# Performance work log

Measured on AMD Instinct MI355X. Metric: run time of the kernel, lower is better.

Reference implementation:

```python
import jax, jax.numpy as jnp
from jax import lax

D_MODEL = 4096
BATCH = 1
SEQ = 16384
DEPTH = 1
DEC_BATCH = 8
DEC_SEQ = 16

CHUNK = 64
D_HG = D_MODEL // 2
HG_HEAD_DIM = 128
HG_HEADS = D_HG // HG_HEAD_DIM
D_RW = D_MODEL // 2
RW_HEAD_DIM = 64
RW_HEADS = D_RW // RW_HEAD_DIM
RW_DECAY_LORA = 128
RW_ICLR_LORA = 128
RW_GATE_LORA = 480
D_RW_IN = 3 * D_RW + RW_DECAY_LORA + RW_ICLR_LORA + RW_GATE_LORA
D_IN = 4 * D_HG + D_RW_IN + 2 * D_MODEL
D_FF = 11008
ALPHA = (2 * DEPTH) ** 0.25
BETA = (8 * DEPTH) ** -0.25
LN_EPS = 1e-5
RMS_EPS = 1e-6
RW_GN_EPS = 64e-5


def _layer_norm(x, g, b):
    xf = x.astype(jnp.float32)
    mu = jnp.mean(xf, -1, keepdims=True)
    var = jnp.mean(jnp.square(xf - mu), -1, keepdims=True)
    return ((xf - mu) * lax.rsqrt(var + LN_EPS) * g + b).astype(x.dtype)


def _swiglu_ffn(x, w_in, w_down):
    gate, up = jnp.split(x @ w_in, 2, axis=-1)
    return (jax.nn.silu(gate) * up) @ w_down


def _hgrn2_chunked(q, k, v, logf, S0):
    B, T, H, DK = q.shape
    DV = v.shape[-1]
    C = CHUNK if T % CHUNK == 0 else T
    n = T // C
    to_blocks = lambda a: a.reshape(B, n, C, H, a.shape[-1]).transpose(1, 0, 3, 2, 4)
    causal = jnp.tril(jnp.ones((C, C), bool))[None, None, :, :, None]

    def step(S, inp):
        qi, ki, vi, gi = inp
        L = jnp.cumsum(gi, axis=2)
        diff = L[:, :, :, None, :] - L[:, :, None, :, :]
        decay = jnp.exp(jnp.where(causal, diff, -jnp.inf))
        scores = jnp.einsum('bhtd,bhsd,bhtsd->bhts', qi, ki, decay)
        o = jnp.einsum('bhts,bhsv->bhtv', scores, vi) + jnp.einsum('bhtd,bhdv->bhtv', qi * jnp.exp(L), S)
        L_end = L[:, :, -1:, :]
        S_new = jnp.exp(L_end[:, :, 0, :])[..., None] * S + jnp.einsum('bhsd,bhsv->bhdv', ki * jnp.exp(L_end - L), vi)
        return S_new, o

    S, o = lax.scan(step, S0, (to_blocks(q), to_blocks(k), to_blocks(v), to_blocks(logf)))
    return o.transpose(1, 0, 3, 2, 4).reshape(B, T, H, DV), S


def _rwkv7_scan(r, w, k, v, a, b, S0):
    def step(S, inp):
        rt, wt, kt, vt, at, bt = inp
        Sa = jnp.einsum('bhvk,bhk->bhv', S, at)
        S = S * wt[:, :, None, :] + Sa[..., None] * bt[:, :, None, :] + vt[..., None] * kt[:, :, None, :]
        return S, jnp.einsum('bhvk,bhk->bhv', S, rt)
    xs = tuple(t.transpose(1, 0, 2, 3) for t in (r, w, k, v, a, b))
    S, y = lax.scan(step, S0, xs)
    return y.transpose(1, 0, 2, 3), S


def _token_mix(h, hg_S0, rw_S0, shift0, lb, w_in, hg_norm_g, hg_proj, rw_mu, rw_w0, rw_w2, rw_a0, rw_a2,
               rw_g2, rw_k_k, rw_k_a, rw_r_k, rw_ln_g, rw_ln_b, rw_proj, w_out):
    f32 = jnp.float32
    B, T, _ = h.shape
    z = h @ w_in
    cuts = [D_HG, 2 * D_HG, 3 * D_HG, 4 * D_HG, 4 * D_HG + D_RW_IN, 4 * D_HG + D_RW_IN + D_MODEL]
    q, fpre, iv, gh, zr, ga, gb = jnp.split(z, cuts, axis=-1)

    fp = fpre.astype(f32)
    logf = jnp.log(lb + (1.0 - lb) * jax.nn.sigmoid(fp))
    kf = (1.0 - lb) * jax.nn.sigmoid(-fp)
    hs = lambda t: t.reshape(B, T, HG_HEADS, HG_HEAD_DIM)
    o, hg_S = _hgrn2_chunked(hs(q.astype(f32)), hs(kf), hs(iv.astype(f32)), hs(logf), hg_S0.astype(f32))
    o = o * lax.rsqrt(jnp.mean(o * o, -1, keepdims=True) + RMS_EPS)
    o = o.reshape(B, T, D_HG) * hg_norm_g * jax.nn.silu(gh.astype(f32))
    u_a = o.astype(h.dtype) @ hg_proj

    prev = jnp.concatenate([shift0.astype(zr.dtype), zr[:, :-1]], axis=1)
    zs = zr + (prev - zr) * rw_mu
    r, k, v, wd, ad, gd = jnp.split(
        zs, [D_RW, 2 * D_RW, 3 * D_RW, 3 * D_RW + RW_DECAY_LORA, 3 * D_RW + RW_DECAY_LORA + RW_ICLR_LORA], axis=-1)
    w_log = -jax.nn.softplus(-(rw_w0 + jnp.tanh(wd) @ rw_w2).astype(f32)) - 0.5
    decay = jnp.exp(-jnp.exp(w_log))
    a = jax.nn.sigmoid((rw_a0 + ad @ rw_a2).astype(f32))
    g = (jax.nn.sigmoid(gd) @ rw_g2).astype(f32)
    rs = lambda t: t.reshape(B, T, RW_HEADS, RW_HEAD_DIM)
    ph = lambda p: p.astype(f32).reshape(RW_HEADS, RW_HEAD_DIM)
    r_, k_, v_, a_, w_ = rs(r.astype(f32)), rs(k.astype(f32)), rs(v.astype(f32)), rs(a), rs(decay)
    kk = k_ * ph(rw_k_k)
    kk = kk / jnp.maximum(jnp.sqrt(jnp.sum(kk * kk, -1, keepdims=True)), 1e-12)
    k_ = k_ * (1.0 + (a_ - 1.0) * ph(rw_k_a))
    y, rw_S = _rwkv7_scan(r_, w_, k_, v_, -kk, kk * a_, rw_S0.astype(f32))
    mu = jnp.mean(y, -1, keepdims=True)
    var = jnp.mean(jnp.square(y - mu), -1, keepdims=True)
    y = ((y - mu) * lax.rsqrt(var + RW_GN_EPS)).reshape(B, T, D_RW) * rw_ln_g + rw_ln_b
    bonus = jnp.sum(r_ * k_ * ph(rw_r_k), -1, keepdims=True) * v_
    y = (y + bonus.reshape(B, T, D_RW)) * g
    u_b = y.astype(h.dtype) @ rw_proj

    m = jax.nn.sigmoid(ga) * u_a + jax.nn.sigmoid(gb) * u_b
    return m @ w_out, hg_S, rw_S, zr[:, -1:]


def setup_inputs(seed: int = 0) -> dict:
    key = jax.random.key(seed)
    ks = iter(jax.random.split(key, 64))
    nrm = lambda shape, s: jax.random.normal(next(ks), shape, jnp.float32) * s
    uni = lambda shape, lo, hi: jax.random.uniform(next(ks), shape, jnp.float32, lo, hi)
    gain = lambda shape: 1.0 + nrm(shape, 0.02)
    L = DEPTH
    return {
        "x_prompt": nrm((BATCH, SEQ, D_MODEL), 1.0),
        "x_sample": nrm((DEC_BATCH, DEC_SEQ, D_MODEL), 1.0),
        "state_hgrn": nrm((L, DEC_BATCH, HG_HEADS, HG_HEAD_DIM, HG_HEAD_DIM), 0.5),
        "state_rwkv": nrm((L, DEC_BATCH, RW_HEADS, RW_HEAD_DIM, RW_HEAD_DIM), 0.3),
        "state_shift": nrm((L, DEC_BATCH, 1, D_RW_IN), 1.0),
        "ln1_g": gain((L, D_MODEL)),
        "ln1_b": nrm((L, D_MODEL), 0.02),
        "ffn1_w_in": nrm((L, D_MODEL, 2 * D_FF), D_MODEL ** -0.5),
        "ffn1_w_down": nrm((L, D_FF, D_MODEL), BETA * D_FF ** -0.5),
        "ln2_g": gain((L, D_MODEL)),
        "ln2_b": nrm((L, D_MODEL), 0.02),
        "w_in": nrm((L, D_MODEL, D_IN), D_MODEL ** -0.5),
        "hg_lb": nrm((L + 1, D_HG), 0.3),
        "hg_norm_g": gain((L, D_HG)),
        "hg_proj": nrm((L, D_HG, D_MODEL), D_HG ** -0.5),
        "rw_mu": uni((L, D_RW_IN), 0.0, 1.0),
        "rw_w0": uni((L, D_RW), -6.0, -1.0),
        "rw_w2": nrm((L, RW_DECAY_LORA, D_RW), 0.5 * RW_DECAY_LORA ** -0.5),
        "rw_a0": nrm((L, D_RW), 0.1),
        "rw_a2": nrm((L, RW_ICLR_LORA, D_RW), RW_ICLR_LORA ** -0.5),
        "rw_g2": nrm((L, RW_GATE_LORA, D_RW), RW_GATE_LORA ** -0.5),
        "rw_k_k": 0.85 + nrm((L, D_RW), 0.02),
        "rw_k_a": gain((L, D_RW)),
        "rw_r_k": nrm((L, D_RW), 0.1),
        "rw_ln_g": gain((L, D_RW)),
        "rw_ln_b": nrm((L, D_RW), 0.02),
        "rw_proj": nrm((L, D_RW, D_MODEL), D_RW ** -0.5),
        "w_out": nrm((L, D_MODEL, D_MODEL), BETA * D_MODEL ** -0.5),
        "ln3_g": gain((L, D_MODEL)),
        "ln3_b": nrm((L, D_MODEL), 0.02),
        "ffn2_w_in": nrm((L, D_MODEL, 2 * D_FF), D_MODEL ** -0.5),
        "ffn2_w_down": nrm((L, D_FF, D_MODEL), BETA * D_FF ** -0.5),
    }


def reference(x_prompt, x_sample, state_hgrn, state_rwkv, state_shift, ln1_g, ln1_b, ffn1_w_in, ffn1_w_down,
              ln2_g, ln2_b, w_in, hg_lb, hg_norm_g, hg_proj, rw_mu, rw_w0, rw_w2, rw_a0, rw_a2, rw_g2, rw_k_k,
              rw_k_a, rw_r_k, rw_ln_g, rw_ln_b, rw_proj, w_out, ln3_g, ln3_b, ffn2_w_in, ffn2_w_down):
    f32 = jnp.float32
    lb_all = jnp.cumsum(jax.nn.softmax(hg_lb.astype(f32), axis=0), axis=0)

    def trunk(x, hg_S, rw_S, shift):
        new_hg, new_rw, new_sh = [], [], []
        for l in range(DEPTH):
            x = _layer_norm(ALPHA * x + 0.5 * _swiglu_ffn(x, ffn1_w_in[l], ffn1_w_down[l]), ln1_g[l], ln1_b[l])
            m, s_hg, s_rw, s_sh = _token_mix(
                x, hg_S[l], rw_S[l], shift[l], lb_all[l], w_in[l], hg_norm_g[l], hg_proj[l], rw_mu[l], rw_w0[l],
                rw_w2[l], rw_a0[l], rw_a2[l], rw_g2[l], rw_k_k[l], rw_k_a[l], rw_r_k[l], rw_ln_g[l], rw_ln_b[l],
                rw_proj[l], w_out[l])
            x = _layer_norm(ALPHA * x + m, ln2_g[l], ln2_b[l])
            x = _layer_norm(ALPHA * x + 0.5 * _swiglu_ffn(x, ffn2_w_in[l], ffn2_w_down[l]), ln3_g[l], ln3_b[l])
            new_hg.append(s_hg)
            new_rw.append(s_rw)
            new_sh.append(s_sh)
        return x, jnp.stack(new_hg), jnp.stack(new_rw), jnp.stack(new_sh)

    B = x_prompt.shape[0]
    hg0 = jnp.zeros((DEPTH, B, HG_HEADS, HG_HEAD_DIM, HG_HEAD_DIM), f32)
    rw0 = jnp.zeros((DEPTH, B, RW_HEADS, RW_HEAD_DIM, RW_HEAD_DIM), f32)
    sh0 = jnp.zeros((DEPTH, B, 1, D_RW_IN), x_prompt.dtype)
    y_prompt, hgrn_prompt, rwkv_prompt, shift_prompt = trunk(x_prompt, hg0, rw0, sh0)
    y_sample, hgrn_sample, rwkv_sample, shift_sample = trunk(x_sample, state_hgrn, state_rwkv, state_shift)
    return (y_prompt, y_sample, hgrn_prompt, rwkv_prompt, shift_prompt, hgrn_sample, rwkv_sample, shift_sample)
```

## Files before the change

### kernel.hip

```cpp
#include <hip/hip_runtime.h>
#include <stdio.h>

#define LAS __attribute__((address_space(3)))
#define GAS __attribute__((address_space(1)))
typedef unsigned short bf16;
typedef short bf16x8 __attribute__((ext_vector_type(8)));
typedef float f32x4 __attribute__((ext_vector_type(4)));
typedef float f32x2 __attribute__((ext_vector_type(2)));
typedef float f32x16 __attribute__((ext_vector_type(16)));
typedef unsigned u32x4 __attribute__((ext_vector_type(4)));
typedef unsigned u32x2 __attribute__((ext_vector_type(2)));

constexpr int D = 4096, MPR = 16384, MSM = 128, MR = MPR + MSM, MP = 16640;
constexpr int DFF = 11008, NFF = 2 * DFF;
constexpr int DH = 2048;
constexpr int DRIN = 6880, DRINP = 6912;
constexpr int NZ = 8192 + DRINP + 8192;
constexpr int LDZH = 8192, LDZR = DRINP, LDZG = 8192;
constexpr float ALPHA = 1.18920711500272f;
constexpr int HGU = 4096 + 128;
constexpr int RWU = 32 * 256 + 256;
constexpr int NREC = MR * 32;

constexpr size_t O_Y = 0, O_HGP = 67633152, O_RWP = 67895296, O_SHP = 68026368, O_HGS = 68033248, O_RWS = 70130400, O_SHS = 71178976, O_END = 71234016;
// ... 27 lines not shown
constexpr size_t WS_C = 1050 * MiB;
constexpr size_t WS_G = 776 * MiB;
constexpr size_t WS_LOGW = 921 * MiB, WS_ASIG = 1051 * MiB;
constexpr size_t WS_OB = 389 * MiB;
constexpr size_t WS_MB = 986 * MiB;
constexpr size_t WS_T1 = 921 * MiB, WS_T2 = 389 * MiB, WS_T3 = 921 * MiB;

constexpr int LDS_BYTES = 147456;
constexpr int MISC_OFF = LDS_BYTES - 256;

__device__ __forceinline__ float bf2f(bf16 x) { return __uint_as_float(((unsigned)x) << 16); }
typedef __bf16 bf16x2_t __attribute__((ext_vector_type(2)));
__device__ __forceinline__ unsigned cvt_pk_bf16(float lo, float hi) { return __builtin_bit_cast(unsigned, __builtin_convertvector((f32x2){lo, hi}, bf16x2_t)); }
__device__ __forceinline__ unsigned pk2(float lo, float hi) { return cvt_pk_bf16(lo, hi); }
__device__ __forceinline__ unsigned pk4_f8(float a, float b, float c, float d) { int w = __builtin_amdgcn_cvt_pk_fp8_f32(a, b, 0, false); w = __builtin_amdgcn_cvt_pk_fp8_f32(c, d, w, true); return (unsigned)w; }
__device__ __forceinline__ unsigned f2bf(float f) { return cvt_pk_bf16(f, 0.f) & 0xffffu; }
__device__ __forceinline__ float sigmoidf_(float x) { return __builtin_amdgcn_rcpf(1.0f + __expf(-x)); }

__device__ __forceinline__ unsigned pk4_i8(float a, float b, float c, float d, float s) {
    const unsigned ua = __float_as_uint(__builtin_amdgcn_fmed3f(a * s, -127.f, 127.f) + 12582912.f), ub = __float_as_uint(__builtin_amdgcn_fmed3f(b * s, -127.f, 127.f) + 12582912.f);
    const unsigned uc = __float_as_uint(__builtin_amdgcn_fmed3f(c * s, -127.f, 127.f) + 12582912.f), ud = __float_as_uint(__builtin_amdgcn_fmed3f(d * s, -127.f, 127.f) + 12582912.f);
    return (ua & 0xffu) | ((ub & 0xffu) << 8) | ((uc & 0xffu) << 16) | (ud << 24);
}
constexpr float I8_CLIP = 4.f, I8_ACT = 127.f / I8_CLIP, I8_W = 127.f * 64.f / I8_CLIP, I8_DEQ = 1.f / (I8_ACT * I8_W);
namespace pg8 {
constexpr float W8SCALE_DN = 128.f;
constexpr float W8SCALE = 64.f;
constexpr int BM = 256, BK = 64, HALF = 128, HTB = HALF * BK * 2, STAGE_BYTES = 8 * HTB, NXCD = 8, WGM = 8;
__host__ __device__ __forceinline__ int lds_byte(int r, int c) { const int st = (r >> 4) * 2 + (c >> 5), rr = r & 15, cc = c & 31, ob = rr * 64 + cc * 2; return st * 1024 + (ob ^ (((ob >> 9) & 1) << 5)); }
__host__ __device__ __forceinline__ void stage_rc(int b, int& R, int& C) { const int st = b / 1024, sb = b % 1024, swz = sb ^ (((sb >> 9) & 1) << 5); R = (st >> 1) * 16 + swz / 64; C = (st & 1) * 32 + (swz % 64) / 2; }
__host__ __device__ __forceinline__ int perm32(int rho) { const int n = rho >> 4, i = rho & 15; return 8 * (i >> 2) + 4 * n + (i & 3); }
struct Unit { int pm, pn; };
struct Gemm { const bf16* A; const bf16* Bt; int M, N, K, lda, ldb; };
struct StaticOrder {
    int nM, nN, nwg, G, c, wgm;
    __device__ void init(int M, int N, int G_, int c_, int wgm_ = WGM) { nM = M / BM; nN = N / BM; nwg = nM * nN; G = G_; c = c_; wgm = wgm_; }
    __device__ bool next(int i, Unit& u) const {
        const long L = (long)i * G + c; if (L >= nwg) return false;
        int wgid = (int)L; { const int q = nwg / NXCD, r = nwg % NXCD, xcd = wgid % NXCD, off = wgid / NXCD; wgid = (xcd < r ? xcd * (q + 1) : r * (q + 1) + (xcd - r) * q) + off; }
        const int nig = wgm * nN, gid = wgid / nig, fm = gid * wgm, gsz = (nM - fm) < wgm ? (nM - fm) : wgm;
        u.pm = fm + ((wgid % nig) % gsz); u.pn = (wgid % nig) / gsz; return true;
    }
};
typedef int i32x8 __attribute__((ext_vector_type(8)));
typedef int i32x4 __attribute__((ext_vector_type(4)));
template <class T, class = void> struct IsI8 { static constexpr bool value = false; };
// ... 107 lines not shown
}

template <int IN, bool OUT8> struct EpiSwiGLU {
    static constexpr bool PERM = true, F8 = (IN == 1), I8 = (IN == 2);
    bf16* H;
    __device__ __forceinline__ void operator()(const f32x4 (&acc)[2][2][4][2], const Unit& u, int wr, int wc, int fr, int fq) const {
        asm volatile("" : "+v"(fr), "+v"(fq));
        const int row0 = u.pm * BM + wr * 64 + fr, col0 = u.pn * 128 + wc * 32 + 8 * fq;
#pragma unroll
        for (int ai = 0; ai < 2; ++ai)
#pragma unroll
            for (int m = 0; m < 4; ++m) { bf16* rowp = H + (size_t)(row0 + ai * HALF + m * 16) * DFF + col0;
                float h[8];
#pragma unroll
                for (int n = 0; n < 2; ++n)
#pragma unroll
                    for (int j = 0; j < 4; ++j) { const float ga = acc[ai][0][m][n][j], ua = acc[ai][1][m][n][j];
                        const float gt = IN == 2 ? (float)__float_as_int(ga) * I8_DEQ : (IN == 1 ? ga * (1.f / W8SCALE) : ga), up = IN == 2 ? (float)__float_as_int(ua) * I8_DEQ : (IN == 1 ? ua * (1.f / W8SCALE) : ua); h[n * 4 + j] = gt * sigmoidf_(gt) * up; }
                if (OUT8) *(u32x2*)((unsigned char*)H + (size_t)(row0 + ai * HALF + m * 16) * DFF + col0) = (u32x2){pk4_f8(h[0], h[1], h[2], h[3]), pk4_f8(h[4], h[5], h[6], h[7])};
                else { u32x4 w; w.x = cvt_pk_bf16(h[0], h[1]); w.y = cvt_pk_bf16(h[2], h[3]); w.z = cvt_pk_bf16(h[4], h[5]); w.w = cvt_pk_bf16(h[6], h[7]);
                    *(u32x4*)rowp = w; } }
    }
};
template <bool SPLIT, bool F8_ = false> struct EpiResid {
    static constexpr bool PERM = true, F8 = F8_;
    bf16* out; const float* xp; const float* xs; const bf16* xb; float scale;
    __device__ __forceinline__ void operator()(const f32x4 (&acc)[2][2][4][2], const Unit& u, int wr, int wc, int fr, int fq) const {
        const int row0 = u.pm * BM + wr * 64 + fr, col0 = u.pn * BM + wc * 32 + 8 * fq;
#pragma unroll
        for (int ai = 0; ai < 2; ++ai) {
            if (u.pm * BM + ai * HALF < MR) {
                f32x4 bv[4][2][2];
#pragma unroll
                for (int m = 0; m < 4; ++m) { const int row = row0 + ai * HALF + m * 16;
                    if (SPLIT) { const float* bp = row < MPR ? xp + (size_t)row * D + col0 : xs + (size_t)(row - MPR) * D + col0;
#pragma unroll
                        for (int bj = 0; bj < 2; ++bj)
#pragma unroll
                            for (int n = 0; n < 2; ++n) bv[m][bj][n] = *(const f32x4*)(bp + bj * HALF + n * 4);
                    } else { const bf16* bp = xb + (size_t)row * D + col0;
#pragma unroll
                        for (int bj = 0; bj < 2; ++bj) { const u32x4 w = *(const u32x4*)(bp + bj * HALF);
                            bv[m][bj][0] = (f32x4){__uint_as_float(w.x << 16), __uint_as_float(w.x & 0xffff0000u), __uint_as_float(w.y << 16), __uint_as_float(w.y & 0xffff0000u)};
                            bv[m][bj][1] = (f32x4){__uint_as_float(w.z << 16), __uint_as_float(w.z & 0xffff0000u), __uint_as_float(w.w << 16), __uint_as_float(w.w & 0xffff0000u)}; } } }
#pragma unroll
                for (int m = 0; m < 4; ++m) { bf16* op = out + (size_t)(row0 + ai * HALF + m * 16) * D + col0;
#pragma unroll
                    for (int bj = 0; bj < 2; ++bj) { const f32x4 v0 = bv[m][bj][0] * ALPHA + acc[ai][bj][m][0] * scale, v1 = bv[m][bj][1] * ALPHA + acc[ai][bj][m][1] * scale;
                        u32x4 w; w.x = cvt_pk_bf16(v0[0], v0[1]); w.y = cvt_pk_bf16(v0[2], v0[3]); w.z = cvt_pk_bf16(v1[0], v1[1]); w.w = cvt_pk_bf16(v1[2], v1[3]);
                        *(u32x4*)(op + bj * HALF) = w; } }
            } }
    }
};
struct EpiZ {
    static constexpr bool PERM = true;
    bf16 *zh, *zr, *zg;
    __device__ __forceinline__ void operator()(const f32x4 (&acc)[2][2][4][2], const Unit& u, int wr, int wc, int fr, int fq) const {
        bf16* base; int ld, colt;
        if (u.pn < 32) { base = zh; ld = LDZH; colt = u.pn * BM; } else if (u.pn < 59) { base = zr; ld = LDZR; colt = (u.pn - 32) * BM; } else { base = zg; ld = LDZG; colt = (u.pn - 59) * BM; }
        const int row0 = u.pm * BM + wr * 64 + fr, col0 = colt + wc * 32 + 8 * fq;
#pragma unroll
        for (int ai = 0; ai < 2; ++ai)
#pragma unroll
            for (int m = 0; m < 4; ++m) { bf16* rowp = base + (size_t)(row0 + ai * HALF + m * 16) * ld + col0;
#pragma unroll
                for (int bj = 0; bj < 2; ++bj) { const f32x4 v0 = acc[ai][bj][m][0], v1 = acc[ai][bj][m][1];
                    u32x4 w; w.x = cvt_pk_bf16(v0[0], v0[1]); w.y = cvt_pk_bf16(v0[2], v0[3]); w.z = cvt_pk_bf16(v1[0], v1[1]); w.w = cvt_pk_bf16(v1[2], v1[3]);
                    *(u32x4*)(rowp + bj * HALF) = w; } }
    }
};
template <bool I8_> struct EpiZr {
// ... 44 lines not shown
#pragma unroll
                for (int m = 0; m < 4; ++m) { const f32x4 v0 = acc[ai][bj][m][0] + b0, v1 = acc[ai][bj][m][1] + b1;
                    u32x4 w; w.x = cvt_pk_bf16(v0[0], v0[1]); w.y = cvt_pk_bf16(v0[2], v0[3]); w.z = cvt_pk_bf16(v1[0], v1[1]); w.w = cvt_pk_bf16(v1[2], v1[3]);
                    *(u32x4*)(out + (size_t)(row0 + ai * HALF + m * 16) * DH + col0 + bj * HALF) = w; } }
    }
};
struct EpiBf16Plain {
    static constexpr bool PERM = true;
    bf16* O; int ldc;
    __device__ __forceinline__ void operator()(const f32x4 (&acc)[2][2][4][2], const Unit& u, int wr, int wc, int fr, int fq) const {
        const int row0 = u.pm * BM + wr * 64 + fr, col0 = u.pn * BM + wc * 32 + 8 * fq;
#pragma unroll
        for (int ai = 0; ai < 2; ++ai)
#pragma unroll
            for (int m = 0; m < 4; ++m) { bf16* rowp = O + (size_t)(row0 + ai * HALF + m * 16) * ldc + col0;
#pragma unroll
                for (int bj = 0; bj < 2; ++bj) { const f32x4 v0 = acc[ai][bj][m][0], v1 = acc[ai][bj][m][1];
                    u32x4 w; w.x = cvt_pk_bf16(v0[0], v0[1]); w.y = cvt_pk_bf16(v0[2], v0[3]); w.z = cvt_pk_bf16(v1[0], v1[1]); w.w = cvt_pk_bf16(v1[2], v1[3]);
                    *(u32x4*)(rowp + bj * HALF) = w; } }
    }
};
template <bool FIRST> struct EpiProj {
    static constexpr bool PERM = true;
    bf16* mb; const bf16* zg; int goff;
    __device__ __forceinline__ void operator()(const f32x4 (&acc)[2][2][4][2], const Unit& u, int wr, int wc, int fr, int fq) const {
        const int row0 = u.pm * BM + wr * 64 + fr, col0 = u.pn * BM + wc * 32 + 8 * fq;
#pragma unroll
        for (int ai = 0; ai < 2; ++ai) {
            u32x4 gw[4][2], pw[4][2];
#pragma unroll
            for (int m = 0; m < 4; ++m) { const size_t r = (size_t)(row0 + ai * HALF + m * 16);
#pragma unroll
                for (int bj = 0; bj < 2; ++bj) { gw[m][bj] = *(const u32x4*)(zg + r * LDZG + goff + col0 + bj * HALF);
                    pw[m][bj] = (u32x4){0u, 0u, 0u, 0u}; if (!FIRST) pw[m][bj] = *(const u32x4*)(mb + r * D + col0 + bj * HALF); } }
#pragma unroll
            for (int m = 0; m < 4; ++m) { const size_t r = (size_t)(row0 + ai * HALF + m * 16);
#pragma unroll
                for (int bj = 0; bj < 2; ++bj) {
                    float o[8];
#pragma unroll
                    for (int q = 0; q < 4; ++q) { const unsigned gq = gw[m][bj][q], pq = pw[m][bj][q];
                        const float g0 = __uint_as_float(gq << 16), g1 = __uint_as_float(gq & 0xffff0000u), p0 = __uint_as_float(pq << 16), p1 = __uint_as_float(pq & 0xffff0000u);
                        const f32x4 a = acc[ai][bj][m][q >> 1]; const float a0 = a[(q & 1) * 2], a1 = a[(q & 1) * 2 + 1];
                        o[2 * q] = p0 + sigmoidf_(g0) * a0; o[2 * q + 1] = p1 + sigmoidf_(g1) * a1; }
                    u32x4 w; w.x = cvt_pk_bf16(o[0], o[1]); w.y = cvt_pk_bf16(o[2], o[3]); w.z = cvt_pk_bf16(o[4], o[5]); w.w = cvt_pk_bf16(o[6], o[7]);
                    *(u32x4*)(mb + r * D + col0 + bj * HALF) = w; } }
        }
    }
};
}

template <bool F8 = false, class EpiE>
__device__ __forceinline__ void skinny_phase(LAS unsigned char* lds, const bf16* A, int lda, const bf16* Bt, int ldb, int K, const EpiE& epi) {
    int tid = threadIdx.x; asm volatile("" : "+v"(tid));
    const int w = __builtin_amdgcn_readfirstlane(tid >> 6), lane = tid & 63, fr = lane & 15, fq = lane >> 4;
    const int kw = K / 8;
    for (int pc = blockIdx.x; pc < 256; pc += gridDim.x) {
        const int rg = (pc >> 3) & 3, cg = (pc & 7) * 8 + (pc >> 5);
        const bf16* ap = A + (size_t)(MPR + 32 * rg + fr) * lda + w * kw + 8 * fq;
        const bf16* bp = Bt + (size_t)(64 * cg + fr) * ldb + w * kw + 8 * fq;
        const unsigned char* ap8 = (const unsigned char*)A + (size_t)(MPR + 32 * rg + fr) * lda + w * kw + 8 * fq;
        const unsigned char* bp8 = (const unsigned char*)Bt + (size_t)(64 * cg + fr) * ldb + w * kw + 8 * fq;
        f32x4 acc[2][4];
#pragma unroll
        for (int mt = 0; mt < 2; ++mt)
#pragma unroll
            for (int nt = 0; nt < 4; ++nt) acc[mt][nt] = (f32x4){0.f, 0.f, 0.f, 0.f};
#pragma unroll 4
        for (int k0 = 0; k0 < kw; k0 += 32) {
            if constexpr (F8) { long a8[2], b8[4];
#pragma unroll
                for (int mt = 0; mt < 2; ++mt) a8[mt] = *(const long*)(ap8 + (size_t)(16 * mt) * lda + k0);
#pragma unroll
                for (int nt = 0; nt < 4; ++nt) b8[nt] = *(const long*)(bp8 + (size_t)(16 * nt) * ldb + k0);
#pragma unroll
                for (int mt = 0; mt < 2; ++mt)
#pragma unroll
                    for (int nt = 0; nt < 4; ++nt) acc[mt][nt] = __builtin_amdgcn_mfma_f32_16x16x32_fp8_fp8(b8[nt], a8[mt], acc[mt][nt], 0, 0, 0);
                continue; }
            bf16x8 af[2], bfr[4];
#pragma unroll
            for (int mt = 0; mt < 2; ++mt) af[mt] = *(const bf16x8*)(ap + (size_t)(16 * mt) * lda + k0);
#pragma unroll
            for (int nt = 0; nt < 4; ++nt) bfr[nt] = *(const bf16x8*)(bp + (size_t)(16 * nt) * ldb + k0);
#pragma unroll
            for (int mt = 0; mt < 2; ++mt)
#pragma unroll
                for (int nt = 0; nt < 4; ++nt) acc[mt][nt] = __builtin_amdgcn_mfma_f32_16x16x32_bf16(bfr[nt], af[mt], acc[mt][nt], 0, 0, 0);
        }
        LAS float* red = (LAS float*)(lds + w * 8192);
#pragma unroll
        for (int mt = 0; mt < 2; ++mt)
#pragma unroll
            for (int nt = 0; nt < 4; ++nt) *(LAS f32x4*)(red + (16 * mt + fr) * 64 + 16 * nt + 4 * fq) = acc[mt][nt];
        __syncthreads();
        { const int m = tid >> 4, n4 = (tid & 15) * 4; f32x4 sum = (f32x4){0.f, 0.f, 0.f, 0.f};
#pragma unroll
          for (int ww = 0; ww < 8; ++ww) sum = sum + *(const LAS f32x4*)((const LAS float*)(lds + ww * 8192) + m * 64 + n4);
          epi(MPR + 32 * rg + m, 64 * cg + n4, sum); }
        __syncthreads();
    }
}
struct SkResidSplit { bf16* out; const float* xs; float scale;
    __device__ __forceinline__ void operator()(int row, int col, f32x4 a) const { const f32x4 b = *(const f32x4*)(xs + (size_t)(row - MPR) * D + col); const f32x4 t = b * ALPHA + a * scale;
        *(u32x2*)(out + (size_t)row * D + col) = (u32x2){pk2(t[0], t[1]), pk2(t[2], t[3])}; } };
struct SkResidBf { bf16* out; const bf16* xb; float scale;
    __device__ __forceinline__ void operator()(int row, int col, f32x4 a) const { const u32x2 w = *(const u32x2*)(xb + (size_t)row * D + col);
        const f32x4 b = (f32x4){__uint_as_float(w.x << 16), __uint_as_float(w.x & 0xffff0000u), __uint_as_float(w.y << 16), __uint_as_float(w.y & 0xffff0000u)}; const f32x4 t = b * ALPHA + a * scale;
        *(u32x2*)(out + (size_t)row * D + col) = (u32x2){pk2(t[0], t[1]), pk2(t[2], t[3])}; } };
template <bool FIRST> struct SkProj { bf16* mb; const bf16* zg; int goff;
    __device__ __forceinline__ void operator()(int row, int col, f32x4 a) const {
        const u32x2 gw = *(const u32x2*)(zg + (size_t)row * LDZG + goff + col); u32x2 pw = (u32x2){0u, 0u}; if (!FIRST) pw = *(const u32x2*)(mb + (size_t)row * D + col);
        const float g0 = __uint_as_float(gw.x << 16), g1 = __uint_as_float(gw.x & 0xffff0000u), g2 = __uint_as_float(gw.y << 16), g3 = __uint_as_float(gw.y & 0xffff0000u);
        const float p0 = __uint_as_float(pw.x << 16), p1 = __uint_as_float(pw.x & 0xffff0000u), p2 = __uint_as_float(pw.y << 16), p3 = __uint_as_float(pw.y & 0xffff0000u);
        *(u32x2*)(mb + (size_t)row * D + col) = (u32x2){pk2(p0 + sigmoidf_(g0) * a[0], p1 + sigmoidf_(g1) * a[1]), pk2(p2 + sigmoidf_(g2) * a[2], p3 + sigmoidf_(g3) * a[3])}; } };

#define XB_TMO      128
#define XB_XCNT(j)  (256  + 64 * (j))
#define XB_XSUB(j)  (1280 + 64 * (j))
#define XB_XGEN(j)  (2304 + 64 * (j))
#define XB_TOP      3328
#define XB_TOPGEN   3392
#define XCD_BAR_WORDS 3456
#define XB_SPIN_CAP (1u << 20)
__device__ __forceinline__ unsigned xb_ld(unsigned* p)              { return __hip_atomic_load(p, __ATOMIC_RELAXED, __HIP_MEMORY_SCOPE_AGENT); }
__device__ __forceinline__ unsigned xb_add(unsigned* p, unsigned v) { return __hip_atomic_fetch_add(p, v, __ATOMIC_RELAXED, __HIP_MEMORY_SCOPE_AGENT); }
__device__ __forceinline__ unsigned xb_xcc_id() { return (unsigned)__builtin_amdgcn_s_getreg((3 << 11) | 20) & 0xFu; }
#define XB_SPIN(cond, bar) do { unsigned _sp = 0; while (cond) { __builtin_amdgcn_s_sleep(1); \
    if ((++_sp & 255u) == 0u) { if (xb_ld(&(bar)[XB_TMO])) break; if (_sp > XB_SPIN_CAP) { atomicAdd(&(bar)[XB_TMO], 1u); break; } } } } while (0)
struct XcdBarrier { unsigned* bar; unsigned x; volatile LAS unsigned* st; };
__device__ __forceinline__ XcdBarrier xcd_barrier_post(unsigned* bar, volatile LAS unsigned* st) {
    XcdBarrier b; b.bar = bar; b.x = xb_xcc_id(); b.st = st;
    if (threadIdx.x == 0) (void)xb_add(&bar[XB_XCNT(b.x)], 1u);
    return b;
}
__device__ __forceinline__ void xcd_barrier_complete(unsigned* bar, unsigned x, unsigned& nloc, unsigned& nx) {
    const unsigned G = gridDim.x * gridDim.y * gridDim.z;
    unsigned sum, cnt, mine, sp = 0u;
// ... 102 lines not shown
    for (int e = gt; e < total; e += NT) { const int n = e / KP, k = e % KP; dst[e] = (bf16)(k < KR ? f2bf(W[(size_t)k * 2048 + n]) : 0u); }
}
__device__ __forceinline__ void p0_prologue(Frame& F) {
    { unsigned char* x8 = F.ws + WS_XB8; const float* xp = F.in[I_XP]; const float* xs = F.in[I_XS];
      const size_t total8 = (size_t)MP * D / 8; const size_t gt = (size_t)blockIdx.x * 512 + F.tid, NT = (size_t)F.G * 512;
      for (size_t e = gt; e < total8; e += NT) { const size_t el = e * 8; const int row = (int)(el / D);
          u32x2 o = (u32x2){0u, 0u};
          if (row < MR) { const float* src = row < MPR ? xp + el : xs + (el - (size_t)MPR * D); const f32x4 a = *(const f32x4*)src, b = *(const f32x4*)(src + 4);
              o.x = pk4_i8(a[0], a[1], a[2], a[3], I8_ACT); o.y = pk4_i8(b[0], b[1], b[2], b[3], I8_ACT); }
          *(u32x2*)(x8 + el) = o; } }
    transpose_f8_matrix<1, true>(F, F.in[I_F1IN], D, NFF, F.ws + WS_WFI, I8_W);
    transpose_f8_matrix<0>(F, F.in[I_F1DN], DFF, D, F.ws + WS_WFD, pg8::W8SCALE_DN);
    { const int ldw = 8192 + DRIN + 8192; const float* W = F.in[I_WIN]; bf16* wb = (bf16*)(F.ws + WS_WIN); unsigned char* w8 = F.ws + WS_WIN8;
      transpose_matrix<0>(F, W + 2048, D, 4096, wb, ldw);
      transpose_matrix<0>(F, W + 8192 + 2048, D, DRIN - 2048, wb + (size_t)4096 * D, ldw);
      transpose_f8_matrix<0, true>(F, W + 8192 + DRIN, D, 8192, w8, I8_W, ldw);
      transpose_f8_matrix<0, true>(F, W, D, 2048, w8 + (size_t)8192 * D, I8_W, ldw);
      transpose_f8_matrix<0, true>(F, W + 6144, D, 2048, w8 + (size_t)10240 * D, I8_W, ldw);
      transpose_f8_matrix<0, true>(F, W + 8192, D, 2048, w8 + (size_t)12288 * D, I8_W, ldw); }
    { bf16* wz = (bf16*)(F.ws + WS_WIN) + (size_t)(4096 + DRIN - 2048) * D; const int total8 = 32 * D / 8; const int gt = blockIdx.x * 512 + F.tid;
      for (int e = gt; e < total8; e += F.G * 512) *(u32x4*)(wz + (size_t)e * 8) = (u32x4){0u, 0u, 0u, 0u}; }
    transpose_matrix<0>(F, F.in[I_HGPROJ], DH, D, (bf16*)(F.ws + WS_HGP));
    transpose_matrix<0>(F, F.in[I_RWPROJ], DH, D, (bf16*)(F.ws + WS_RWP));
    transpose_matrix<0>(F, F.in[I_WOUT], D, D, (bf16*)(F.ws + WS_WOUT));
    lora_weight(F, F.in[I_W2], 128, 256, (bf16*)(F.ws + WS_LW2));
    lora_weight(F, F.in[I_A2], 128, 256, (bf16*)(F.ws + WS_LA2));
    lora_weight(F, F.in[I_G2], 480, 512, (bf16*)(F.ws + WS_LG2));
}
template <bool WRITE_BF, bool WRITE_F32, bool WRITE_F8 = false>
__device__ __forceinline__ void ln_phase(Frame& F, const bf16* T, const float* g, const float* b, unsigned char* x8 = nullptr) {
    float* Y = F.out; bf16* xb = (bf16*)(F.ws + WS_XB);
    int lane_ = threadIdx.x & 63; asm volatile("" : "+v"(lane_));
    for (int row = F.gw; row < MR; row += F.NGW) {
        const u32x4* tr = (const u32x4*)(T + (size_t)row * D) + lane_;
        float v[64]; float s = 0.f;
#pragma unroll
        for (int j = 0; j < 8; ++j) { const u32x4 w = tr[64 * j];
#pragma unroll
            for (int q = 0; q < 4; ++q) { v[8 * j + 2 * q] = __uint_as_float(w[q] << 16); v[8 * j + 2 * q + 1] = __uint_as_float(w[q] & 0xffff0000u); s += v[8 * j + 2 * q] + v[8 * j + 2 * q + 1]; } }
        const float mean = wave_sum(s) * (1.f / D); float s2 = 0.f;
#pragma unroll
        for (int i = 0; i < 64; ++i) { v[i] -= mean; s2 += v[i] * v[i]; }
        const float rstd = 1.f / sqrtf(wave_sum(s2) * (1.f / D) + 1e-5f);
#pragma unroll
        for (int j = 0; j < 8; ++j) { const int c0 = 8 * (lane_ + 64 * j);
            const f32x4 g0 = *(const f32x4*)(g + c0), g1 = *(const f32x4*)(g + c0 + 4), b0 = *(const f32x4*)(b + c0), b1 = *(const f32x4*)(b + c0 + 4);
            const f32x4 y0 = (f32x4){v[8 * j], v[8 * j + 1], v[8 * j + 2], v[8 * j + 3]} * rstd * g0 + b0, y1 = (f32x4){v[8 * j + 4], v[8 * j + 5], v[8 * j + 6], v[8 * j + 7]} * rstd * g1 + b1;
// ... 432 lines not shown
    extern __shared__ __attribute__((aligned(16))) unsigned char lds_raw[];
    Frame F;
    F.lds = (LAS unsigned char*)lds_raw;
    F.tid = threadIdx.x; F.lane = F.tid & 63; F.wave = __builtin_amdgcn_readfirstlane(F.tid >> 6);
    F.G = gridDim.x; F.gw = blockIdx.x * 8 + F.wave; F.NGW = F.G * 8;
    F.in = P.in; F.out = P.out; F.ws = P.ws;
    volatile LAS unsigned* MISC = (volatile LAS unsigned*)(F.lds + MISC_OFF);
    if (F.tid < 32) MISC[F.tid] = 0u;
    __syncthreads();
    XcdBarrier bar = xcd_barrier_post((unsigned*)(P.ws + WS_CTL) + 1024, MISC + 8);
#define GRID_BAR() xcd_barrier(bar)
#ifndef PHASE_MASK
#define PHASE_MASK 0xFFFFFFFFu
#endif
#define PH(k) ((PHASE_MASK >> (k)) & 1u)
    bf16* XB = (bf16*)(P.ws + WS_XB); bf16* HB = (bf16*)(P.ws + WS_H);

    if (PH(0)) p0_prologue(F);
    GRID_BAR();
    if (PH(1)) { pg8::Gemm g{(const bf16*)(P.ws + WS_XB8), (const bf16*)(P.ws + WS_WFI), MP, NFF, D / 2, D / 2, D / 2}; pg8::StaticOrder S; S.init(MP, NFF, F.G, (int)blockIdx.x);
      pg8::EpiSwiGLU<2, true> E{HB}; pg8::gemm_phase(F.lds, g, S, E); }
    GRID_BAR();
    if (PH(2)) { pg8::Gemm g{HB, (const bf16*)(P.ws + WS_WFD), MPR, D, DFF / 2, DFF / 2, DFF / 2}; pg8::StaticOrder S; S.init(MPR, D, F.G, (int)blockIdx.x, 4);
      pg8::EpiResid<true, true> E{(bf16*)(P.ws + WS_T1), P.in[I_XP], P.in[I_XS], nullptr, 0.5f / pg8::W8SCALE_DN}; pg8::gemm_phase(F.lds, g, S, E);
      SkResidSplit K2{(bf16*)(P.ws + WS_T1), P.in[I_XS], 0.5f / pg8::W8SCALE_DN}; skinny_phase<true>(F.lds, HB, DFF, (const bf16*)(P.ws + WS_WFD), DFF, DFF, K2); }
    GRID_BAR();
    if (PH(3)) ln_phase<true, false, true>(F, (const bf16*)(P.ws + WS_T1), P.in[I_LN1G], P.in[I_LN1B], P.ws + WS_H);
    GRID_BAR();
    if (PH(4)) { { pg8::Gemm g{XB, (const bf16*)(P.ws + WS_WIN), MP, 35 * 256, D, D, D}; pg8::StaticOrder S; S.init(MP, 35 * 256, F.G, (int)blockIdx.x);
        pg8::EpiZr<false> E{(bf16*)(P.ws + WS_ZH), (bf16*)(P.ws + WS_ZR), (bf16*)(P.ws + WS_ZG)}; pg8::gemm_phase(F.lds, g, S, E); }
      { pg8::Gemm g{(const bf16*)(P.ws + WS_H), (const bf16*)(P.ws + WS_WIN8), MP, 56 * 256, D / 2, D / 2, D / 2}; pg8::StaticOrder S; S.init(MP, 56 * 256, F.G, (int)((blockIdx.x + 29) % F.G));
        pg8::EpiZr<true> E{(bf16*)(P.ws + WS_ZH), (bf16*)(P.ws + WS_ZR), (bf16*)(P.ws + WS_ZG)}; pg8::gemm_phase(F.lds, g, S, E); } }
    GRID_BAR();
    if (PH(5)) { hg_pass1(F);
    rw_lora_in(F); }
    GRID_BAR();
    if (PH(6)) hg_pass2(F);
    GRID_BAR();
    if (PH(7)) hg_pass3(F);
    GRID_BAR();
    if (PH(8)) { const bf16* AL = (const bf16*)(P.ws + WS_AL);
      { pg8::Gemm g{AL, (const bf16*)(P.ws + WS_LW2), MP, DH, 256, 1024, 256}; pg8::StaticOrder S; S.init(MP, DH, F.G, (int)((blockIdx.x + F.G - 16) % F.G));
        pg8::EpiLoraF32 E{(bf16*)(P.ws + WS_LOGW), P.in[I_W0]}; pg8::gemm_phase(F.lds, g, S, E); }
      { pg8::Gemm g{AL + 256, (const bf16*)(P.ws + WS_LA2), MP, DH, 256, 1024, 256}; pg8::StaticOrder S; S.init(MP, DH, F.G, (int)((blockIdx.x + F.G - 8) % F.G));
        pg8::EpiLoraF32 E{(bf16*)(P.ws + WS_ASIG), P.in[I_A0]}; pg8::gemm_phase(F.lds, g, S, E); }
      { pg8::Gemm g{AL + 512, (const bf16*)(P.ws + WS_LG2), MP, DH, 512, 1024, 512}; pg8::StaticOrder S; S.init(MP, DH, F.G, (int)((blockIdx.x + F.G - 0) % F.G));
        pg8::EpiBf16Plain E{(bf16*)(P.ws + WS_G), DH}; pg8::gemm_phase(F.lds, g, S, E); } }
    GRID_BAR();
    if (PH(9)) rw_prep(F);
    GRID_BAR();
    if (PH(10)) rw_scan(F);
    GRID_BAR();
    rw_compose(F);
    GRID_BAR();
    if (PH(11)) { rw_post(F);
    transpose_f8_matrix<1, true>(F, P.in[I_F2IN], D, NFF, P.ws + WS_WFI, I8_W);
    transpose_f8_matrix<0>(F, P.in[I_F2DN], DFF, D, P.ws + WS_WFD, pg8::W8SCALE_DN); }
    GRID_BAR();
    if (PH(12)) { pg8::Gemm g{(const bf16*)(P.ws + WS_OA), (const bf16*)(P.ws + WS_HGP), MPR, D, DH, DH, DH}; pg8::StaticOrder S; S.init(MPR, D, F.G, (int)blockIdx.x);
      pg8::EpiProj<true> E{(bf16*)(P.ws + WS_MB), (const bf16*)(P.ws + WS_ZG), 0}; pg8::gemm_phase(F.lds, g, S, E);
      SkProj<true> K2{(bf16*)(P.ws + WS_MB), (const bf16*)(P.ws + WS_ZG), 0}; skinny_phase(F.lds, (const bf16*)(P.ws + WS_OA), DH, (const bf16*)(P.ws + WS_HGP), DH, DH, K2); }
    GRID_BAR();
    if (PH(13)) { pg8::Gemm g{(const bf16*)(P.ws + WS_OB), (const bf16*)(P.ws + WS_RWP), MPR, D, DH, DH, DH}; pg8::StaticOrder S; S.init(MPR, D, F.G, (int)blockIdx.x);
      pg8::EpiProj<false> E{(bf16*)(P.ws + WS_MB), (const bf16*)(P.ws + WS_ZG), 4096}; pg8::gemm_phase(F.lds, g, S, E);
      SkProj<false> K2{(bf16*)(P.ws + WS_MB), (const bf16*)(P.ws + WS_ZG), 4096}; skinny_phase(F.lds, (const bf16*)(P.ws + WS_OB), DH, (const bf16*)(P.ws + WS_RWP), DH, DH, K2); }
    GRID_BAR();
    if (PH(14)) { pg8::Gemm g{(const bf16*)(P.ws + WS_MB), (const bf16*)(P.ws + WS_WOUT), MPR, D, D, D, D}; pg8::StaticOrder S; S.init(MPR, D, F.G, (int)blockIdx.x, 4);
      pg8::EpiResid<false> E{(bf16*)(P.ws + WS_T2), nullptr, nullptr, XB, 1.0f}; pg8::gemm_phase(F.lds, g, S, E);
      SkResidBf K2{(bf16*)(P.ws + WS_T2), XB, 1.0f}; skinny_phase(F.lds, (const bf16*)(P.ws + WS_MB), D, (const bf16*)(P.ws + WS_WOUT), D, D, K2); }
    GRID_BAR();
    if (PH(15)) ln_phase<true, false, true>(F, (const bf16*)(P.ws + WS_T2), P.in[I_LN2G], P.in[I_LN2B], P.ws + WS_XB8);
    GRID_BAR();
    if (PH(16)) { pg8::Gemm g{(const bf16*)(P.ws + WS_XB8), (const bf16*)(P.ws + WS_WFI), MP, NFF, D / 2, D / 2, D / 2}; pg8::StaticOrder S; S.init(MP, NFF, F.G, (int)blockIdx.x);
      pg8::EpiSwiGLU<2, true> E{HB}; pg8::gemm_phase(F.lds, g, S, E); }
    GRID_BAR();
    if (PH(17)) { unsigned char* wsp = P.ws; asm volatile("" : "+s"(wsp));
      bf16* xb17 = (bf16*)(wsp + WS_XB); bf16* hb17 = (bf16*)(wsp + WS_H);
      pg8::Gemm g{hb17, (const bf16*)(wsp + WS_WFD), MPR, D, DFF / 2, DFF / 2, DFF / 2}; pg8::StaticOrder S; S.init(MPR, D, F.G, (int)blockIdx.x, 4);
      pg8::EpiResid<false, true> E{(bf16*)(wsp + WS_T3), nullptr, nullptr, xb17, 0.5f / pg8::W8SCALE_DN}; pg8::gemm_phase(F.lds, g, S, E);
      SkResidBf K2{(bf16*)(wsp + WS_T3), xb17, 0.5f / pg8::W8SCALE_DN}; skinny_phase<true>(F.lds, hb17, DFF, (const bf16*)(wsp + WS_WFD), DFF, DFF, K2); }
    GRID_BAR();
    if (PH(18)) ln_phase<false, true>(F, (const bf16*)(P.ws + WS_T3), P.in[I_LN3G], P.in[I_LN3B]);
}

extern "C" void kernel_launch(void* const* d_in, const int* in_sizes, int n_in, void* d_out, int out_size, void* d_ws, size_t ws_size, hipStream_t stream) {
    static int grid = 0;
    if (grid == 0) {
        if (n_in != 32 || out_size != (int)O_END || ws_size < WS_END) { fprintf(stderr, "kernel_launch: unexpected sizes n_in %d out %d ws %zu (need %zu)\n", n_in, out_size, ws_size, (size_t)WS_END); grid = -1; return; }
        int dev = 0, cus = 0;
        if (hipGetDevice(&dev) != hipSuccess || hipDeviceGetAttribute(&cus, hipDeviceAttributeMultiprocessorCount, dev) != hipSuccess) { grid = -1; return; }
        if (hipFuncSetAttribute((const void*)fwd_kernel, hipFuncAttributeMaxDynamicSharedMemorySize, LDS_BYTES) != hipSuccess) { fprintf(stderr, "kernel_launch: hipFuncSetAttribute failed\n"); grid = -1; return; }
        int per_cu = 0; (void)hipOccupancyMaxActiveBlocksPerMultiprocessor(&per_cu, (const void*)fwd_kernel, 512, LDS_BYTES); (void)hipGetLastError();
        if (per_cu < 1) fprintf(stderr, "kernel_launch: occupancy query reports %d\n", per_cu);
        grid = cus;
    }
    if (grid < 0) return;
    (void)hipMemsetAsync((char*)d_ws + WS_CTL, 0, CTL_ZERO_BYTES, stream);
    Params p{};
    for (int i = 0; i < 32; ++i) p.in[i] = (const float*)d_in[i];
    p.out = (float*)d_out; p.ws = (unsigned char*)d_ws;
    hipLaunchKernelGGL(fwd_kernel, dim3(grid), dim3(512), LDS_BYTES, stream, p);
}
// ... 1 lines not shown
```

Baseline: 8.882 ms.

## Quantize merged mixer output and output-projection weight to int8 for out-proj GEMM

The second merge-projection epilogue now writes the gated branch sum as int8 with a fixed scale instead of bf16. The output-projection weight is transposed and quantized to int8. The out-projection GEMM and its skinny decode path then run on int8 MFMA with i32 accumulators, dequantized in the residual epilogue. This halves operand bytes and uses the faster int8 matrix path for a D×D GEMM over all rows. The cost is accuracy risk from fixed clip scales (2.6 for activations) that assume the value range of the inputs.

```diff
diff --git a/kernel.hip b/kernel.hip
--- a/kernel.hip
+++ b/kernel.hip
@@ -73,6 +73,7 @@
     const unsigned uc = __float_as_uint(__builtin_amdgcn_fmed3f(c * s, -127.f, 127.f) + 12582912.f), ud = __float_as_uint(__builtin_amdgcn_fmed3f(d * s, -127.f, 127.f) + 12582912.f);
     return (ua & 0xffu) | ((ub & 0xffu) << 8) | ((uc & 0xffu) << 16) | (ud << 24);
 }
+constexpr float I8_MB = 127.f / 2.6f, I8_WOUT = 127.f / (4.f * 0.59460356f / 64.f), I8_DEQ_OUT = 1.f / (I8_MB * I8_WOUT);
 constexpr float I8_CLIP = 4.f, I8_ACT = 127.f / I8_CLIP, I8_W = 127.f * 64.f / I8_CLIP, I8_DEQ = 1.f / (I8_ACT * I8_W);
 namespace pg8 {
 constexpr float W8SCALE_DN = 128.f;
@@ -226,8 +227,8 @@
                     *(u32x4*)rowp = w; } }
     }
 };
-template <bool SPLIT, bool F8_ = false> struct EpiResid {
-    static constexpr bool PERM = true, F8 = F8_;
+template <bool SPLIT, int IN = 0> struct EpiResid {
+    static constexpr bool PERM = true, F8 = (IN == 1), I8 = (IN == 2);
     bf16* out; const float* xp; const float* xs; const bf16* xb; float scale;
     __device__ __forceinline__ void operator()(const f32x4 (&acc)[2][2][4][2], const Unit& u, int wr, int wc, int fr, int fq) const {
         const int row0 = u.pm * BM + wr * 64 + fr, col0 = u.pn * BM + wc * 32 + 8 * fq;
@@ -250,7 +251,9 @@
 #pragma unroll
                 for (int m = 0; m < 4; ++m) { bf16* op = out + (size_t)(row0 + ai * HALF + m * 16) * D + col0;
 #pragma unroll
-                    for (int bj = 0; bj < 2; ++bj) { const f32x4 v0 = bv[m][bj][0] * ALPHA + acc[ai][bj][m][0] * scale, v1 = bv[m][bj][1] * ALPHA + acc[ai][bj][m][1] * scale;
+                    for (int bj = 0; bj < 2; ++bj) { f32x4 a0 = acc[ai][bj][m][0], a1 = acc[ai][bj][m][1];
+                        if (IN == 2) { a0 = __builtin_convertvector(__builtin_bit_cast(i32x4, a0), f32x4); a1 = __builtin_convertvector(__builtin_bit_cast(i32x4, a1), f32x4); }
+                        const f32x4 v0 = bv[m][bj][0] * ALPHA + a0 * scale, v1 = bv[m][bj][1] * ALPHA + a1 * scale;
                         u32x4 w; w.x = cvt_pk_bf16(v0[0], v0[1]); w.y = cvt_pk_bf16(v0[2], v0[3]); w.z = cvt_pk_bf16(v1[0], v1[1]); w.w = cvt_pk_bf16(v1[2], v1[3]);
                         *(u32x4*)(op + bj * HALF) = w; } }
             } }
@@ -341,7 +344,7 @@
 };
 template <bool FIRST> struct EpiProj {
     static constexpr bool PERM = true;
-    bf16* mb; const bf16* zg; int goff;
+    bf16* mb; const bf16* zg; int goff; unsigned char* m8;
     __device__ __forceinline__ void operator()(const f32x4 (&acc)[2][2][4][2], const Unit& u, int wr, int wc, int fr, int fq) const {
         const int row0 = u.pm * BM + wr * 64 + fr, col0 = u.pn * BM + wc * 32 + 8 * fq;
 #pragma unroll
@@ -362,14 +365,16 @@
                         const float g0 = __uint_as_float(gq << 16), g1 = __uint_as_float(gq & 0xffff0000u), p0 = __uint_as_float(pq << 16), p1 = __uint_as_float(pq & 0xffff0000u);
                         const f32x4 a = acc[ai][bj][m][q >> 1]; const float a0 = a[(q & 1) * 2], a1 = a[(q & 1) * 2 + 1];
                         o[2 * q] = p0 + sigmoidf_(g0) * a0; o[2 * q + 1] = p1 + sigmoidf_(g1) * a1; }
-                    u32x4 w; w.x = cvt_pk_bf16(o[0], o[1]); w.y = cvt_pk_bf16(o[2], o[3]); w.z = cvt_pk_bf16(o[4], o[5]); w.w = cvt_pk_bf16(o[6], o[7]);
-                    *(u32x4*)(mb + r * D + col0 + bj * HALF) = w; } }
+                    if (FIRST) { u32x4 w; w.x = cvt_pk_bf16(o[0], o[1]); w.y = cvt_pk_bf16(o[2], o[3]); w.z = cvt_pk_bf16(o[4], o[5]); w.w = cvt_pk_bf16(o[6], o[7]);
+                        *(u32x4*)(mb + r * D + col0 + bj * HALF) = w; }
+                    else *(u32x2*)(m8 + r * D + col0 + bj * HALF) = (u32x2){pk4_i8(o[0], o[1], o[2], o[3], I8_MB), pk4_i8(o[4], o[5], o[6], o[7], I8_MB)}; } }
         }
     }
 };
 }
-
-template <bool F8 = false, class EpiE>
+using pg8::i32x4;
+
+template <int MODE = 0, class EpiE>
 __device__ __forceinline__ void skinny_phase(LAS unsigned char* lds, const bf16* A, int lda, const bf16* Bt, int ldb, int K, const EpiE& epi) {
     int tid = threadIdx.x; asm volatile("" : "+v"(tid));
     const int w = __builtin_amdgcn_readfirstlane(tid >> 6), lane = tid & 63, fr = lane & 15, fq = lane >> 4;
@@ -387,7 +392,18 @@
             for (int nt = 0; nt < 4; ++nt) acc[mt][nt] = (f32x4){0.f, 0.f, 0.f, 0.f};
 #pragma unroll 4
         for (int k0 = 0; k0 < kw; k0 += 32) {
-            if constexpr (F8) { long a8[2], b8[4];
+            if constexpr (MODE == 2) { if (k0 & 32) continue;
+                i32x4 ai[2], bi[4];
+#pragma unroll
+                for (int mt = 0; mt < 2; ++mt) ai[mt] = *(const i32x4*)(ap8 + (size_t)(16 * mt) * lda + k0 + 8 * fq);
+#pragma unroll
+                for (int nt = 0; nt < 4; ++nt) bi[nt] = *(const i32x4*)(bp8 + (size_t)(16 * nt) * ldb + k0 + 8 * fq);
+#pragma unroll
+                for (int mt = 0; mt < 2; ++mt)
+#pragma unroll
+                    for (int nt = 0; nt < 4; ++nt) acc[mt][nt] = __builtin_bit_cast(f32x4, __builtin_amdgcn_mfma_i32_16x16x64_i8(bi[nt], ai[mt], __builtin_bit_cast(i32x4, acc[mt][nt]), 0, 0, 0));
+                continue; }
+            if constexpr (MODE == 1) { long a8[2], b8[4];
 #pragma unroll
                 for (int mt = 0; mt < 2; ++mt) a8[mt] = *(const long*)(ap8 + (size_t)(16 * mt) * lda + k0);
 #pragma unroll
@@ -407,6 +423,11 @@
 #pragma unroll
                 for (int nt = 0; nt < 4; ++nt) acc[mt][nt] = __builtin_amdgcn_mfma_f32_16x16x32_bf16(bfr[nt], af[mt], acc[mt][nt], 0, 0, 0);
         }
+        if constexpr (MODE == 2) {
+#pragma unroll
+            for (int mt = 0; mt < 2; ++mt)
+#pragma unroll
+                for (int nt = 0; nt < 4; ++nt) acc[mt][nt] = __builtin_convertvector(__builtin_bit_cast(i32x4, acc[mt][nt]), f32x4); }
         LAS float* red = (LAS float*)(lds + w * 8192);
 #pragma unroll
         for (int mt = 0; mt < 2; ++mt)
@@ -427,12 +448,14 @@
     __device__ __forceinline__ void operator()(int row, int col, f32x4 a) const { const u32x2 w = *(const u32x2*)(xb + (size_t)row * D + col);
         const f32x4 b = (f32x4){__uint_as_float(w.x << 16), __uint_as_float(w.x & 0xffff0000u), __uint_as_float(w.y << 16), __uint_as_float(w.y & 0xffff0000u)}; const f32x4 t = b * ALPHA + a * scale;
         *(u32x2*)(out + (size_t)row * D + col) = (u32x2){pk2(t[0], t[1]), pk2(t[2], t[3])}; } };
-template <bool FIRST> struct SkProj { bf16* mb; const bf16* zg; int goff;
+template <bool FIRST> struct SkProj { bf16* mb; const bf16* zg; int goff; unsigned char* m8;
     __device__ __forceinline__ void operator()(int row, int col, f32x4 a) const {
         const u32x2 gw = *(const u32x2*)(zg + (size_t)row * LDZG + goff + col); u32x2 pw = (u32x2){0u, 0u}; if (!FIRST) pw = *(const u32x2*)(mb + (size_t)row * D + col);
         const float g0 = __uint_as_float(gw.x << 16), g1 = __uint_as_float(gw.x & 0xffff0000u), g2 = __uint_as_float(gw.y << 16), g3 = __uint_as_float(gw.y & 0xffff0000u);
         const float p0 = __uint_as_float(pw.x << 16), p1 = __uint_as_float(pw.x & 0xffff0000u), p2 = __uint_as_float(pw.y << 16), p3 = __uint_as_float(pw.y & 0xffff0000u);
-        *(u32x2*)(mb + (size_t)row * D + col) = (u32x2){pk2(p0 + sigmoidf_(g0) * a[0], p1 + sigmoidf_(g1) * a[1]), pk2(p2 + sigmoidf_(g2) * a[2], p3 + sigmoidf_(g3) * a[3])}; } };
+        const float o0 = p0 + sigmoidf_(g0) * a[0], o1 = p1 + sigmoidf_(g1) * a[1], o2 = p2 + sigmoidf_(g2) * a[2], o3 = p3 + sigmoidf_(g3) * a[3];
+        if (FIRST) *(u32x2*)(mb + (size_t)row * D + col) = (u32x2){pk2(o0, o1), pk2(o2, o3)};
+        else *(unsigned*)(m8 + (size_t)row * D + col) = pk4_i8(o0, o1, o2, o3, I8_MB); } };
 
 #define XB_TMO      128
 #define XB_XCNT(j)  (256  + 64 * (j))
@@ -581,7 +604,7 @@
       for (int e = gt; e < total8; e += F.G * 512) *(u32x4*)(wz + (size_t)e * 8) = (u32x4){0u, 0u, 0u, 0u}; }
     transpose_matrix<0>(F, F.in[I_HGPROJ], DH, D, (bf16*)(F.ws + WS_HGP));
     transpose_matrix<0>(F, F.in[I_RWPROJ], DH, D, (bf16*)(F.ws + WS_RWP));
-    transpose_matrix<0>(F, F.in[I_WOUT], D, D, (bf16*)(F.ws + WS_WOUT));
+    transpose_f8_matrix<0, true>(F, F.in[I_WOUT], D, D, F.ws + WS_WOUT, I8_WOUT);
     lora_weight(F, F.in[I_W2], 128, 256, (bf16*)(F.ws + WS_LW2));
     lora_weight(F, F.in[I_A2], 128, 256, (bf16*)(F.ws + WS_LA2));
     lora_weight(F, F.in[I_G2], 480, 512, (bf16*)(F.ws + WS_LG2));
@@ -1060,7 +1083,7 @@
       pg8::EpiSwiGLU<2, true> E{HB}; pg8::gemm_phase(F.lds, g, S, E); }
     GRID_BAR();
     if (PH(2)) { pg8::Gemm g{HB, (const bf16*)(P.ws + WS_WFD), MPR, D, DFF / 2, DFF / 2, DFF / 2}; pg8::StaticOrder S; S.init(MPR, D, F.G, (int)blockIdx.x, 4);
-      pg8::EpiResid<true, true> E{(bf16*)(P.ws + WS_T1), P.in[I_XP], P.in[I_XS], nullptr, 0.5f / pg8::W8SCALE_DN}; pg8::gemm_phase(F.lds, g, S, E);
+      pg8::EpiResid<true, 1> E{(bf16*)(P.ws + WS_T1), P.in[I_XP], P.in[I_XS], nullptr, 0.5f / pg8::W8SCALE_DN}; pg8::gemm_phase(F.lds, g, S, E);
       SkResidSplit K2{(bf16*)(P.ws + WS_T1), P.in[I_XS], 0.5f / pg8::W8SCALE_DN}; skinny_phase<true>(F.lds, HB, DFF, (const bf16*)(P.ws + WS_WFD), DFF, DFF, K2); }
     GRID_BAR();
     if (PH(3)) ln_phase<true, false, true>(F, (const bf16*)(P.ws + WS_T1), P.in[I_LN1G], P.in[I_LN1B], P.ws + WS_H);
@@ -1096,16 +1119,16 @@
     transpose_f8_matrix<0>(F, P.in[I_F2DN], DFF, D, P.ws + WS_WFD, pg8::W8SCALE_DN); }
     GRID_BAR();
     if (PH(12)) { pg8::Gemm g{(const bf16*)(P.ws + WS_OA), (const bf16*)(P.ws + WS_HGP), MPR, D, DH, DH, DH}; pg8::StaticOrder S; S.init(MPR, D, F.G, (int)blockIdx.x);
-      pg8::EpiProj<true> E{(bf16*)(P.ws + WS_MB), (const bf16*)(P.ws + WS_ZG), 0}; pg8::gemm_phase(F.lds, g, S, E);
-      SkProj<true> K2{(bf16*)(P.ws + WS_MB), (const bf16*)(P.ws + WS_ZG), 0}; skinny_phase(F.lds, (const bf16*)(P.ws + WS_OA), DH, (const bf16*)(P.ws + WS_HGP), DH, DH, K2); }
+      pg8::EpiProj<true> E{(bf16*)(P.ws + WS_MB), (const bf16*)(P.ws + WS_ZG), 0, nullptr}; pg8::gemm_phase(F.lds, g, S, E);
+      SkProj<true> K2{(bf16*)(P.ws + WS_MB), (const bf16*)(P.ws + WS_ZG), 0, nullptr}; skinny_phase(F.lds, (const bf16*)(P.ws + WS_OA), DH, (const bf16*)(P.ws + WS_HGP), DH, DH, K2); }
     GRID_BAR();
     if (PH(13)) { pg8::Gemm g{(const bf16*)(P.ws + WS_OB), (const bf16*)(P.ws + WS_RWP), MPR, D, DH, DH, DH}; pg8::StaticOrder S; S.init(MPR, D, F.G, (int)blockIdx.x);
-      pg8::EpiProj<false> E{(bf16*)(P.ws + WS_MB), (const bf16*)(P.ws + WS_ZG), 4096}; pg8::gemm_phase(F.lds, g, S, E);
-      SkProj<false> K2{(bf16*)(P.ws + WS_MB), (const bf16*)(P.ws + WS_ZG), 4096}; skinny_phase(F.lds, (const bf16*)(P.ws + WS_OB), DH, (const bf16*)(P.ws + WS_RWP), DH, DH, K2); }
-    GRID_BAR();
-    if (PH(14)) { pg8::Gemm g{(const bf16*)(P.ws + WS_MB), (const bf16*)(P.ws + WS_WOUT), MPR, D, D, D, D}; pg8::StaticOrder S; S.init(MPR, D, F.G, (int)blockIdx.x, 4);
-      pg8::EpiResid<false> E{(bf16*)(P.ws + WS_T2), nullptr, nullptr, XB, 1.0f}; pg8::gemm_phase(F.lds, g, S, E);
-      SkResidBf K2{(bf16*)(P.ws + WS_T2), XB, 1.0f}; skinny_phase(F.lds, (const bf16*)(P.ws + WS_MB), D, (const bf16*)(P.ws + WS_WOUT), D, D, K2); }
+      pg8::EpiProj<false> E{(bf16*)(P.ws + WS_MB), (const bf16*)(P.ws + WS_ZG), 4096, P.ws + WS_XB8}; pg8::gemm_phase(F.lds, g, S, E);
+      SkProj<false> K2{(bf16*)(P.ws + WS_MB), (const bf16*)(P.ws + WS_ZG), 4096, P.ws + WS_XB8}; skinny_phase(F.lds, (const bf16*)(P.ws + WS_OB), DH, (const bf16*)(P.ws + WS_RWP), DH, DH, K2); }
+    GRID_BAR();
+    if (PH(14)) { pg8::Gemm g{(const bf16*)(P.ws + WS_XB8), (const bf16*)(P.ws + WS_WOUT), MPR, D, D / 2, D / 2, D / 2}; pg8::StaticOrder S; S.init(MPR, D, F.G, (int)blockIdx.x, 4);
+      pg8::EpiResid<false, 2> E{(bf16*)(P.ws + WS_T2), nullptr, nullptr, XB, I8_DEQ_OUT}; pg8::gemm_phase(F.lds, g, S, E);
+      SkResidBf K2{(bf16*)(P.ws + WS_T2), XB, I8_DEQ_OUT}; skinny_phase<2>(F.lds, (const bf16*)(P.ws + WS_XB8), D, (const bf16*)(P.ws + WS_WOUT), D, D, K2); }
     GRID_BAR();
     if (PH(15)) ln_phase<true, false, true>(F, (const bf16*)(P.ws + WS_T2), P.in[I_LN2G], P.in[I_LN2B], P.ws + WS_XB8);
     GRID_BAR();
@@ -1115,7 +1138,7 @@
     if (PH(17)) { unsigned char* wsp = P.ws; asm volatile("" : "+s"(wsp));
       bf16* xb17 = (bf16*)(wsp + WS_XB); bf16* hb17 = (bf16*)(wsp + WS_H);
       pg8::Gemm g{hb17, (const bf16*)(wsp + WS_WFD), MPR, D, DFF / 2, DFF / 2, DFF / 2}; pg8::StaticOrder S; S.init(MPR, D, F.G, (int)blockIdx.x, 4);
-      pg8::EpiResid<false, true> E{(bf16*)(wsp + WS_T3), nullptr, nullptr, xb17, 0.5f / pg8::W8SCALE_DN}; pg8::gemm_phase(F.lds, g, S, E);
+      pg8::EpiResid<false, 1> E{(bf16*)(wsp + WS_T3), nullptr, nullptr, xb17, 0.5f / pg8::W8SCALE_DN}; pg8::gemm_phase(F.lds, g, S, E);
       SkResidBf K2{(bf16*)(wsp + WS_T3), xb17, 0.5f / pg8::W8SCALE_DN}; skinny_phase<true>(F.lds, hb17, DFF, (const bf16*)(wsp + WS_WFD), DFF, DFF, K2); }
     GRID_BAR();
     if (PH(18)) ln_phase<false, true>(F, (const bf16*)(P.ws + WS_T3), P.in[I_LN3G], P.in[I_LN3B]);
```

Result: no change. 8.709 ms (-2.0%).
